# Kernel optimization log

Measured on AMD Instinct MI355X. Metric: run time of the kernel, lower is better.

Reference implementation:

```python
"""Hybrid parallel-branch decoder layer (Griffin-style gated merge of two causal token mixers).

Per layer:
  h = RMSNorm(x)
  [q | k | v | u | g_attn | g_pool] = h @ w_in          (one combined input projection)
  branch A: MoBA block-sparse causal attention (QK-norm, partial rotary on first quarter of head dims)
  branch B: multi-scale causal pooling mixer (windows 2/4/8/16 per channel group, minus token,
            per-group linear, per-channel scale)
  m = sigmoid(g_attn) * (A @ w_up_attn) + sigmoid(g_pool) * (B @ w_up_pool)
  x = x + m @ w_out
  x = x + relu(RMSNorm(x) @ w_ff1)^2 @ w_ff2

Input  x: (BATCH, SEQ, D_MODEL) float32.
Output  : (BATCH, SEQ, D_MODEL).
"""
import jax, jax.numpy as jnp
from jax import lax

D_MODEL = 1024
BATCH = 8
SEQ = 2048
DEPTH = 1

ATTN_HEADS = 8
HEAD_DIM = 64
ATTN_WIDTH = ATTN_HEADS * HEAD_DIM
MOBA_BLOCK = 256
MOBA_TOPK = 3
ROPE_THETA = 500000.0
ROPE_DIM = HEAD_DIM // 4
QUERY_CHUNK = 16
POOL_WINDOWS = (2, 4, 8, 16)
POOL_GROUPS = len(POOL_WINDOWS)
POOL_GROUP_WIDTH = 128
POOL_WIDTH = POOL_GROUPS * POOL_GROUP_WIDTH
D_FF = 4 * D_MODEL
IN_WIDTH = 3 * ATTN_WIDTH + POOL_WIDTH + 2 * D_MODEL
RMS_EPS = 1e-6


def rms_norm(x, g):
    xf = x.astype(jnp.float32)
    y = xf * lax.rsqrt(jnp.mean(xf * xf, axis=-1, keepdims=True) + RMS_EPS)
    return (y * g.astype(jnp.float32)).astype(x.dtype)


def partial_rope(x, pos):
    half = ROPE_DIM // 2
    inv_freq = ROPE_THETA ** (-jnp.arange(half, dtype=jnp.float32) / half)
    ang = pos.astype(jnp.float32)[:, None] * inv_freq[None, :]
    cos = jnp.cos(ang)[None, :, None, :]
    sin = jnp.sin(ang)[None, :, None, :]
    xr = x[..., :ROPE_DIM].astype(jnp.float32)
    x1, x2 = xr[..., :half], xr[..., half:]
    rot = jnp.concatenate([x1 * cos - x2 * sin, x2 * cos + x1 * sin], axis=-1)
    return jnp.concatenate([rot.astype(x.dtype), x[..., ROPE_DIM:]], axis=-1)


def moba_attention(q, k, v):
    B, H, S, Dh = q.shape
    nb = -(-S // MOBA_BLOCK)
    pad = nb * MOBA_BLOCK - S
    kb = jnp.pad(k, ((0, 0), (0, 0), (0, pad), (0, 0))).reshape(B, H, nb, MOBA_BLOCK, Dh)
    vb = jnp.pad(v, ((0, 0), (0, 0), (0, pad), (0, 0))).reshape(B, H, nb, MOBA_BLOCK, Dh)
    counts = jnp.clip(S - jnp.arange(nb) * MOBA_BLOCK, 1, MOBA_BLOCK).astype(jnp.float32)
    k_mean = jnp.sum(kb.astype(jnp.float32), axis=3) / counts[:, None]
    gate = jnp.einsum('bhsd,bhnd->bhsn', q.astype(jnp.float32), k_mean)
    q_blk = jnp.arange(S) // MOBA_BLOCK
    fully_past = jnp.arange(nb)[None, :] < q_blk[:, None]
    gate = jnp.where(fully_past, gate, -jnp.inf)
    n_sel = min(MOBA_TOPK, nb)
    _, top_idx = lax.top_k(gate, n_sel)
    top_ok = top_idx < q_blk[:, None]

    scale = Dh ** -0.5
    n_chunks = S // QUERY_CHUNK
    bi = jnp.arange(B)[:, None, None, None]
    hi = jnp.arange(H)[None, :, None, None]

    def chunk(c):
        s0 = c * QUERY_CHUNK
        qc = lax.dynamic_slice_in_dim(q, s0, QUERY_CHUNK, axis=2)
        idx = lax.dynamic_slice_in_dim(top_idx, s0, QUERY_CHUNK, axis=2)
        ok = lax.dynamic_slice_in_dim(top_ok, s0, QUERY_CHUNK, axis=2)
        blk = s0 // MOBA_BLOCK
        k_own = lax.dynamic_index_in_dim(kb, blk, axis=2, keepdims=False)
        v_own = lax.dynamic_index_in_dim(vb, blk, axis=2, keepdims=False)
        k_sel = kb[bi, hi, idx]
        v_sel = vb[bi, hi, idx]
        s_own = jnp.einsum('bhqd,bhkd->bhqk', qc, k_own,
                           preferred_element_type=jnp.float32) * scale
        qpos = s0 + jnp.arange(QUERY_CHUNK)
        kpos = blk * MOBA_BLOCK + jnp.arange(MOBA_BLOCK)
        s_own = jnp.where(kpos[None, :] <= qpos[:, None], s_own, -jnp.inf)
        s_sel = jnp.einsum('bhqd,bhqnkd->bhqnk', qc, k_sel,
                           preferred_element_type=jnp.float32) * scale
        s_sel = jnp.where(ok[..., None], s_sel, -jnp.inf)
        s_sel = s_sel.reshape(B, H, QUERY_CHUNK, n_sel * MOBA_BLOCK)
        p = jax.nn.softmax(jnp.concatenate([s_own, s_sel], axis=-1), axis=-1).astype(v.dtype)
        p_own = p[..., :MOBA_BLOCK]
        p_sel = p[..., MOBA_BLOCK:].reshape(B, H, QUERY_CHUNK, n_sel, MOBA_BLOCK)
        o = (jnp.einsum('bhqk,bhkd->bhqd', p_own, v_own, preferred_element_type=jnp.float32)
             + jnp.einsum('bhqnk,bhqnkd->bhqd', p_sel, v_sel, preferred_element_type=jnp.float32))
        return o.astype(q.dtype)

    out = lax.map(chunk, jnp.arange(n_chunks))
    return out.transpose(1, 2, 0, 3, 4).reshape(B, H, S, Dh)


def multiscale_pool(u, w_grp, chan_scale):
    B, S, _ = u.shape
    uf = u.astype(jnp.float32).reshape(B, S, POOL_GROUPS, POOL_GROUP_WIDTH)
    csum = jnp.cumsum(uf, axis=1)
    t = jnp.arange(S)
    pooled = []
    for g, w in enumerate(POOL_WINDOWS):
        c = csum[:, :, g]
        c_lag = jnp.pad(c[:, :S - w], ((0, 0), (w, 0), (0, 0)))
        cnt = jnp.minimum(t + 1, w).astype(jnp.float32)
        pooled.append((c - c_lag) / cnt[None, :, None])
    pooled = jnp.stack(pooled, axis=2) - uf
    y = jnp.einsum('bsgc,gcd->bsgd', pooled, w_grp.astype(jnp.float32))
    y = y.reshape(B, S, POOL_WIDTH) * chan_scale.astype(jnp.float32)
    return y.astype(u.dtype)


def setup_inputs(seed: int = 0) -> dict:
    key = jax.random.key(seed)
    ks = jax.random.split(key, 14)
    f32 = jnp.float32

    def nrm(k, shape, fan_in):
        return jax.random.normal(k, shape, f32) * (fan_in ** -0.5)

    x = jax.random.normal(ks[0], (BATCH, SEQ, D_MODEL), f32)
    norm_mix = 1.0 + 0.02 * jax.random.normal(ks[1], (DEPTH, D_MODEL), f32)
    w_in = nrm(ks[2], (DEPTH, D_MODEL, IN_WIDTH), D_MODEL)
    q_norm = 1.0 + 0.02 * jax.random.normal(ks[3], (DEPTH, HEAD_DIM), f32)
    k_norm = 1.0 + 0.02 * jax.random.normal(ks[4], (DEPTH, HEAD_DIM), f32)
    w_pool_grp = nrm(ks[5], (DEPTH, POOL_GROUPS, POOL_GROUP_WIDTH, POOL_GROUP_WIDTH), POOL_GROUP_WIDTH)
    pool_scale = 1.0 + 0.02 * jax.random.normal(ks[6], (DEPTH, POOL_WIDTH), f32)
    w_up_attn = nrm(ks[7], (DEPTH, ATTN_WIDTH, D_MODEL), ATTN_WIDTH)
    w_up_pool = nrm(ks[8], (DEPTH, POOL_WIDTH, D_MODEL), POOL_WIDTH)
    w_out = nrm(ks[9], (DEPTH, D_MODEL, D_MODEL), D_MODEL)
    norm_mlp = 1.0 + 0.02 * jax.random.normal(ks[10], (DEPTH, D_MODEL), f32)
    w_ff1 = nrm(ks[11], (DEPTH, D_MODEL, D_FF), D_MODEL)
    w_ff2 = nrm(ks[12], (DEPTH, D_FF, D_MODEL), D_FF)
    return {"x": x, "norm_mix": norm_mix, "w_in": w_in, "q_norm": q_norm, "k_norm": k_norm,
            "w_pool_grp": w_pool_grp, "pool_scale": pool_scale, "w_up_attn": w_up_attn,
            "w_up_pool": w_up_pool, "w_out": w_out, "norm_mlp": norm_mlp,
            "w_ff1": w_ff1, "w_ff2": w_ff2}


def reference(x, norm_mix, w_in, q_norm, k_norm, w_pool_grp, pool_scale, w_up_attn,
              w_up_pool, w_out, norm_mlp, w_ff1, w_ff2):
    B, S, _ = x.shape
    pos = jnp.arange(S)
    splits = [ATTN_WIDTH, 2 * ATTN_WIDTH, 3 * ATTN_WIDTH,
              3 * ATTN_WIDTH + POOL_WIDTH, 3 * ATTN_WIDTH + POOL_WIDTH + D_MODEL]
    for l in range(DEPTH):
        h = rms_norm(x, norm_mix[l])
        proj = h @ w_in[l]
        q, k, v, u, g_a, g_p = jnp.split(proj, splits, axis=-1)
        q = partial_rope(rms_norm(q.reshape(B, S, ATTN_HEADS, HEAD_DIM), q_norm[l]), pos)
        k = partial_rope(rms_norm(k.reshape(B, S, ATTN_HEADS, HEAD_DIM), k_norm[l]), pos)
        v = v.reshape(B, S, ATTN_HEADS, HEAD_DIM)
        o_attn = moba_attention(q.transpose(0, 2, 1, 3), k.transpose(0, 2, 1, 3),
                                v.transpose(0, 2, 1, 3))
        o_attn = o_attn.transpose(0, 2, 1, 3).reshape(B, S, ATTN_WIDTH)
        o_pool = multiscale_pool(u, w_pool_grp[l], pool_scale[l])
        gate_a = jax.nn.sigmoid(g_a.astype(jnp.float32))
        gate_p = jax.nn.sigmoid(g_p.astype(jnp.float32))
        merged = (gate_a * (o_attn @ w_up_attn[l]).astype(jnp.float32)
                  + gate_p * (o_pool @ w_up_pool[l]).astype(jnp.float32)).astype(x.dtype)
        x = x + merged @ w_out[l]
        h2 = rms_norm(x, norm_mlp[l])
        x = x + jnp.square(jax.nn.relu(h2 @ w_ff1[l])) @ w_ff2[l]
    return x
```

## Files before the change

### kernel.hip

```cpp
#include <hip/hip_runtime.h>
#include <hip/hip_cooperative_groups.h>
#include <cstdio>
#include <cstdint>
namespace cg = cooperative_groups;
#ifndef MK_N_LAUNCHES
#define MK_N_LAUNCHES 1
#endif
namespace pg8 {
#define PG8_LAS __attribute__((address_space(3)))
typedef unsigned short bf16_t;
typedef short bf16x8 __attribute__((ext_vector_type(8)));
typedef float f32x4 __attribute__((ext_vector_type(4)));
typedef unsigned u32x4 __attribute__((ext_vector_type(4)));
constexpr int BM = 256, BK = 64, HALF = 128, HTB = HALF * BK * 2  , STAGE_BYTES = 8 * HTB, NXCD = 8, WGM = 8;

__host__ __device__ __forceinline__ int lds_byte(int r, int c) { const int st = (r >> 4) * 2 + (c >> 5), rr = r & 15, cc = c & 31, ob = rr * 64 + cc * 2; return st * 1024 + (ob ^ (((ob >> 9) & 1) << 5)); }
__host__ __device__ __forceinline__ void stage_rc(int b, int& R, int& C) { const int st = b / 1024, sb = b % 1024, swz = sb ^ (((sb >> 9) & 1) << 5); R = (st >> 1) * 16 + swz / 64; C = (st & 1) * 32 + (swz % 64) / 2; }
__host__ __device__ __forceinline__ int perm32(int rho) { const int n = rho >> 4, i = rho & 15; return 8 * (i >> 2) + 4 * n + (i & 3); }

struct Unit { int pm, pn, part; };
struct Gemm { const bf16_t* A0; const bf16_t* A1; const bf16_t* B0; const bf16_t* B1; int M, N, K; };

struct StaticOrder {
    int nM, nN, nwg, G, c;
// ... 53 lines not shown
                    const float* rp = rope + pos * 16;
#pragma unroll
                    for (int n = 0; n < 2; ++n) {
                        const f32x4 c = *(const f32x4*)(rp + 4 * n), s = *(const f32x4*)(rp + 8 + 4 * n); f32x4 p;
#pragma unroll
                        for (int j = 0; j < 4; ++j) p[j] = __shfl_xor(y[0][n][j], 16);
                        const f32x4 r0 = y[0][n] * c - p * s, r1 = y[0][n] * c + p * s;
                        if (fq == 0) y[0][n] = r0; else if (fq == 1) y[0][n] = r1;
                    }
                    if (isk) {
#pragma unroll
                        for (int bj = 0; bj < 2; ++bj)
#pragma unroll
                            for (int n = 0; n < 2; ++n) ks[bj][n] += y[bj][n];
                    }
                    bf16_t* rowp = O + (size_t)row * 512 + head * 64 + 8 * fq;
#pragma unroll
                    for (int bj = 0; bj < 2; ++bj) *(u32x4*)(rowp + 32 * bj) = pack8(y[bj][0] * osc, y[bj][1] * osc);
                }
            if (isk) {
                float* kp = kmsum + ((size_t)u.pm * 8 + head) * 64 + 8 * fq;
#pragma unroll
                for (int bj = 0; bj < 2; ++bj)
#pragma unroll
                    for (int n = 0; n < 2; ++n)
#pragma unroll
                        for (int j = 0; j < 4; ++j) {
                            float v = ks[bj][n][j];
                            v += __shfl_xor(v, 1); v += __shfl_xor(v, 2); v += __shfl_xor(v, 4); v += __shfl_xor(v, 8);
                            if (fr == 0) atomicAdd(kp + 32 * bj + 4 * n + j, v);
                        }
            }
        } else {
            const bool sg = pn >= 8;
            bf16_t* O = sg ? base + (size_t)(32u << 20) + (size_t)((pn - 8) >> 2) * (16u << 20) : base + (size_t)(pn >> 1) * (8u << 20);
            const int ldc = sg ? 1024 : 512, cb = sg ? ((pn - 8) & 3) * 256 : (pn & 1) * 256;
            const int col0 = cb + wc * 64 + 8 * fq;
#pragma unroll
            for (int ai = 0; ai < 2; ++ai)
#pragma unroll
                for (int m = 0; m < 4; ++m) {
                    bf16_t* rowp = O + (size_t)(row0 + ai * HALF + m * 16) * ldc + col0;
#pragma unroll
                    for (int bj = 0; bj < 2; ++bj) {
                        f32x4 v0 = acc[ai][bj][m][0], v1 = acc[ai][bj][m][1];
                        if (sg) {
#pragma unroll
                            for (int j = 0; j < 4; ++j) { v0[j] = sigm(v0[j]); v1[j] = sigm(v1[j]); }
                        }
                        *(u32x4*)(rowp + 32 * bj) = pack8(v0, v1);
                    }
                }
        }
    }
};

struct EpiMerge {
    static constexpr bool DUAL = true;
    const bf16_t *GA, *GP; bf16_t* MG;
    __device__ __forceinline__ void operator()(f32x4 (&acc)[2][2][4][2], const Unit& u, int wr, int wc, int fr, int fq) const {
        const int row0 = u.pm * BM + wr * 64 + fr, col0 = u.pn * BM + wc * 64 + 8 * fq;
#pragma unroll
        for (int ai = 0; ai < 2; ++ai)
#pragma unroll
            for (int m = 0; m < 4; ++m) {
                const size_t off = (size_t)(row0 + ai * HALF + m * 16) * 1024 + col0;
#pragma unroll
                for (int bj = 0; bj < 2; ++bj) {
                    f32x4 p0, p1; unpack8(*(const u32x4*)(GP + off + 32 * bj), p0, p1);
                    if (u.part == 0) {
                        f32x4 a0, a1; unpack8(*(const u32x4*)(GA + off + 32 * bj), a0, a1);
#pragma unroll
                        for (int j = 0; j < 4; ++j) { acc[ai][bj][m][0][j] *= a0[j] * __builtin_amdgcn_rcpf(p0[j]); acc[ai][bj][m][1][j] *= a1[j] * __builtin_amdgcn_rcpf(p1[j]); }
                    } else {
                        *(u32x4*)(MG + off + 32 * bj) = pack8(acc[ai][bj][m][0] * p0, acc[ai][bj][m][1] * p1);
                    }
                }
            }
    }
};

struct EpiX1 {
    static constexpr bool DUAL = false;
    const float* x; float* x1; bf16_t* AN; const float* g; float* rowss;
    __device__ __forceinline__ void operator()(f32x4 (&acc)[2][2][4][2], const Unit& u, int wr, int wc, int fr, int fq) const {
        const int row0 = u.pm * BM + wr * 64 + fr, col0 = u.pn * BM + wc * 64 + 8 * fq;
        f32x4 gw[2][2];
#pragma unroll
        for (int bj = 0; bj < 2; ++bj)
#pragma unroll
            for (int n = 0; n < 2; ++n) gw[bj][n] = *(const f32x4*)(g + col0 + 32 * bj + 4 * n);
#pragma unroll
        for (int ai = 0; ai < 2; ++ai)
#pragma unroll
            for (int m = 0; m < 4; ++m) {
                const int row = row0 + ai * HALF + m * 16; const size_t off = (size_t)row * 1024 + col0; float ss = 0.f;
#pragma unroll
                for (int bj = 0; bj < 2; ++bj) {
                    const f32x4 v0 = *(const f32x4*)(x + off + 32 * bj) + acc[ai][bj][m][0], v1 = *(const f32x4*)(x + off + 32 * bj + 4) + acc[ai][bj][m][1];
                    *(f32x4*)(x1 + off + 32 * bj) = v0; *(f32x4*)(x1 + off + 32 * bj + 4) = v1;
                    ss += (v0[0] * v0[0] + v0[1] * v0[1]) + (v0[2] * v0[2] + v0[3] * v0[3]) + (v1[0] * v1[0] + v1[1] * v1[1]) + (v1[2] * v1[2] + v1[3] * v1[3]);
                    *(u32x4*)(AN + off + 32 * bj) = pack8(v0 * gw[bj][0], v1 * gw[bj][1]);
                }
                ss += __shfl_xor(ss, 16); ss += __shfl_xor(ss, 32);
                if (fq == 0) atomicAdd(rowss + row, ss);
            }
    }
};

struct EpiRelu2 {
    static constexpr bool DUAL = false;
    const float* rowss; bf16_t* H;
    __device__ __forceinline__ void operator()(f32x4 (&acc)[2][2][4][2], const Unit& u, int wr, int wc, int fr, int fq) const {
        const int row0 = u.pm * BM + wr * 64 + fr, col0 = u.pn * BM + wc * 64 + 8 * fq;
#pragma unroll
        for (int ai = 0; ai < 2; ++ai)
#pragma unroll
            for (int m = 0; m < 4; ++m) {
                const int row = row0 + ai * HALF + m * 16; const float rstd = __builtin_amdgcn_rsqf(rowss[row] * (1.0f / 1024.0f) + RMS_EPS);
                bf16_t* rowp = H + (size_t)row * 4096 + col0;
#pragma unroll
                for (int bj = 0; bj < 2; ++bj) {
                    f32x4 v0 = acc[ai][bj][m][0] * rstd, v1 = acc[ai][bj][m][1] * rstd;
#pragma unroll
                    for (int j = 0; j < 4; ++j) { const float a = fmaxf(v0[j], 0.f), b = fmaxf(v1[j], 0.f); v0[j] = a * a; v1[j] = b * b; }
                    *(u32x4*)(rowp + 32 * bj) = pack8(v0, v1);
                }
            }
    }
};

struct EpiOut {
    static constexpr bool DUAL = false;
    float* out;
    __device__ __forceinline__ void operator()(f32x4 (&acc)[2][2][4][2], const Unit& u, int wr, int wc, int fr, int fq) const {
        const int row0 = u.pm * BM + wr * 64 + fr, col0 = u.pn * BM + wc * 64 + 8 * fq;
#pragma unroll
        for (int ai = 0; ai < 2; ++ai)
#pragma unroll
            for (int m = 0; m < 4; ++m) {
                float* rowp = out + (size_t)(row0 + ai * HALF + m * 16) * 1024 + col0;
#pragma unroll
                for (int bj = 0; bj < 2; ++bj) {
                    const f32x4 v0 = *(const f32x4*)(rowp + 32 * bj) + acc[ai][bj][m][0], v1 = *(const f32x4*)(rowp + 32 * bj + 4) + acc[ai][bj][m][1];
                    *(f32x4*)(rowp + 32 * bj) = v0; *(f32x4*)(rowp + 32 * bj + 4) = v1;
                }
            }
    }
};

template <class Epi, class Sched, bool ALIGN_EPI = false, bool SP2 = false>
__device__ __forceinline__ void gemm_phase(PG8_LAS unsigned char* lds, const Gemm g, const Sched& S, const Epi& E) {
    const int tid = threadIdx.x, wid = __builtin_amdgcn_readfirstlane(tid >> 6), lane = tid & 63, wr = wid >> 2, wc = wid & 3, fr = lane & 15, fq = lane >> 4;
    const int K = g.K, nt = K / BK;
    unsigned voffA[2], voffB[2];
#pragma unroll
    for (int i = 0; i < 2; ++i) { int R, C; stage_rc(tid * 16 + i * 8192, R, C); const int Rb = 64 * (R >> 5) + perm32(R & 31);
        voffA[i] = (unsigned)(R * K + C) * 2u; voffB[i] = (unsigned)(Rb * K + C) * 2u; }
    const size_t kstep = (size_t)(BK * 2);
    const size_t hstep = (size_t)HALF * K * 2; const size_t hstepB = (size_t)32 * K * 2;
    const size_t tstep = 2 * hstep;
    const unsigned ldsw = (unsigned)wid * 1024u;
    const int aoff = lds_byte(wr * 64 + fr, fq * 8), boff = lds_byte(wc * 32 + fr, fq * 8);
#define PG8_SA(b, h) (((b) * 2 + (h)) * HTB)
#define PG8_SB(b, h) ((4 + (b) * 2 + (h)) * HTB)
#define PG8_STAGE(bufoff, gbase, voff) do { _Pragma("unroll") for (int _i = 0; _i < 2; ++_i) \
        __builtin_amdgcn_global_load_lds((const unsigned*)((const char*)(gbase) + (voff)[_i]), (PG8_LAS unsigned*)(lds + (bufoff) + ldsw + _i * 8192), 16, 0, 0); } while (0)
#define PG8_LDA(dst, b, h) do { _Pragma("unroll") for (int m = 0; m < 4; ++m) _Pragma("unroll") for (int k = 0; k < 2; ++k) dst[m][k] = *(const PG8_LAS bf16x8*)(lds + PG8_SA(b, h) + aoff + m * 2048 + k * 1024); } while (0)
#define PG8_LDB(dst, b, h) do { _Pragma("unroll") for (int n = 0; n < 2; ++n) _Pragma("unroll") for (int k = 0; k < 2; ++k) dst[n][k] = *(const PG8_LAS bf16x8*)(lds + PG8_SB(b, h) + boff + n * 2048 + k * 1024); } while (0)
#define PG8_MMA(ai, bj, At, Bt) do { __builtin_amdgcn_s_setprio(1); _Pragma("unroll") for (int m = 0; m < 4; ++m) _Pragma("unroll") for (int n = 0; n < 2; ++n) _Pragma("unroll") for (int k = 0; k < 2; ++k) \
        acc[ai][bj][m][n] = __builtin_amdgcn_mfma_f32_16x16x32_bf16(Bt[n][k], At[m][k], acc[ai][bj][m][n], 0, 0, 0); __builtin_amdgcn_s_setprio(0); } while (0)
#define PG8_WAIT_V(n) asm volatile("s_waitcnt vmcnt(" #n ")" ::: "memory")
#define PG8_WAIT_L(n) asm volatile("s_waitcnt lgkmcnt(" #n ")" ::: "memory")
#define PG8_BAR __builtin_amdgcn_s_barrier()
#define PG8_SCHED __builtin_amdgcn_sched_barrier(0)
    Unit cur, nxt; int ui = 0;
    if (!S.next(0, cur)) return;
    f32x4 acc[2][2][4][2];
#pragma unroll
    for (int a = 0; a < 2; ++a)
#pragma unroll
        for (int b = 0; b < 2; ++b)
#pragma unroll
            for (int m = 0; m < 4; ++m)
#pragma unroll
                for (int n = 0; n < 2; ++n) acc[a][b][m][n] = (f32x4){0.f, 0.f, 0.f, 0.f};
    bf16x8 At[4][2], B0[2][2], B1[2][2];
    const char* cA = (const char*)(cur.part ? g.A1 : g.A0) + (size_t)cur.pm * tstep; const char* cB = (const char*)(cur.part ? g.B1 : g.B0) + (size_t)cur.pn * tstep;
    if constexpr (SP2) {
        PG8_STAGE(PG8_SB(0, 0), cB, voffB); PG8_STAGE(PG8_SB(0, 1), cB + hstepB, voffB); PG8_STAGE(PG8_SA(0, 0), cA, voffA); PG8_STAGE(PG8_SA(0, 1), cA + hstep, voffA);
        if (wr == 1) PG8_BAR;
        PG8_WAIT_V(2); PG8_BAR;
        PG8_STAGE(PG8_SB(1, 0), cB + kstep, voffB); PG8_STAGE(PG8_SA(1, 0), cA + kstep, voffA); PG8_STAGE(PG8_SB(1, 1), cB + hstepB + kstep, voffB);
        PG8_WAIT_V(6); PG8_BAR;
    } else {
        PG8_STAGE(PG8_SB(0, 0), cB, voffB); PG8_STAGE(PG8_SA(0, 0), cA, voffA); PG8_STAGE(PG8_SB(0, 1), cB + hstepB, voffB); PG8_STAGE(PG8_SA(0, 1), cA + hstep, voffA);
        if (wr == 1) PG8_BAR;
        PG8_WAIT_V(4); PG8_BAR;
        PG8_STAGE(PG8_SB(1, 0), cB + kstep, voffB); PG8_STAGE(PG8_SA(1, 0), cA + kstep, voffA); PG8_STAGE(PG8_SB(1, 1), cB + hstepB + kstep, voffB);
        PG8_WAIT_V(6); PG8_BAR;
    }
    for (;;) {
        const bool has_next = S.next(ui + 1, nxt);
        const char* nA = has_next ? (const char*)(nxt.part ? g.A1 : g.A0) + (size_t)nxt.pm * tstep : cA; const char* nB = has_next ? (const char*)(nxt.part ? g.B1 : g.B0) + (size_t)nxt.pn * tstep : cB;
        for (int t = 0; t < nt; t += 2) {
            const bool last = (t == nt - 2);
            const char* a1 = cA + (size_t)(t + 1) * kstep;
            const char* a2 = last ? nA : cA + (size_t)(t + 2) * kstep; const char* b2 = last ? nB : cB + (size_t)(t + 2) * kstep;
            const char* a3 = a2 + kstep; const char* b3 = b2 + kstep;
            if constexpr (SP2) {
            PG8_LDB(B0, 0, 0); PG8_LDB(B1, 0, 1); PG8_SCHED; PG8_LDA(At, 0, 0); PG8_STAGE(PG8_SA(1, 1), a1 + hstep, voffA);
            PG8_WAIT_V(8); PG8_WAIT_L(0); PG8_BAR; PG8_MMA(0, 0, At, B0); PG8_MMA(0, 1, At, B1); PG8_BAR; PG8_SCHED;
            PG8_LDA(At, 0, 1); PG8_STAGE(PG8_SB(0, 0), b2, voffB); PG8_STAGE(PG8_SB(0, 1), b2 + hstepB, voffB); PG8_STAGE(PG8_SA(0, 0), a2, voffA);
            PG8_WAIT_V(8); PG8_WAIT_L(0); PG8_BAR; PG8_MMA(1, 0, At, B0); PG8_MMA(1, 1, At, B1); PG8_BAR; PG8_SCHED;
            PG8_LDB(B0, 1, 0); PG8_LDB(B1, 1, 1); PG8_SCHED; PG8_LDA(At, 1, 0); PG8_STAGE(PG8_SA(0, 1), a2 + hstep, voffA);
            PG8_WAIT_V(8); PG8_WAIT_L(0); PG8_BAR; PG8_MMA(0, 0, At, B0); PG8_MMA(0, 1, At, B1); PG8_BAR; PG8_SCHED;
            PG8_LDA(At, 1, 1); PG8_STAGE(PG8_SB(1, 0), b3, voffB); PG8_STAGE(PG8_SB(1, 1), b3 + hstepB, voffB); PG8_STAGE(PG8_SA(1, 0), a3, voffA);
            PG8_WAIT_V(8); PG8_WAIT_L(0); PG8_BAR; PG8_MMA(1, 0, At, B0); PG8_MMA(1, 1, At, B1); PG8_BAR; PG8_SCHED;
            } else {
            PG8_LDB(B0, 0, 0); PG8_SCHED; PG8_LDA(At, 0, 0); PG8_STAGE(PG8_SA(1, 1), a1 + hstep, voffA);
            PG8_WAIT_L(8); PG8_BAR; PG8_WAIT_L(0); PG8_MMA(0, 0, At, B0); PG8_BAR; PG8_SCHED;
            PG8_LDB(B1, 0, 1); PG8_STAGE(PG8_SB(0, 0), b2, voffB);
            PG8_BAR; PG8_WAIT_L(0); PG8_MMA(0, 1, At, B1); PG8_BAR;
            PG8_LDA(At, 0, 1); PG8_STAGE(PG8_SA(0, 0), a2, voffA);
            PG8_BAR; PG8_WAIT_L(0); PG8_MMA(1, 0, At, B0); PG8_BAR; PG8_SCHED;
            PG8_STAGE(PG8_SB(0, 1), b2 + hstepB, voffB);
            PG8_WAIT_V(6); PG8_BAR; PG8_MMA(1, 1, At, B1); PG8_BAR;
            PG8_LDB(B0, 1, 0); PG8_SCHED; PG8_LDA(At, 1, 0); PG8_STAGE(PG8_SA(0, 1), a2 + hstep, voffA);
// ... 251 lines not shown
  { float sacc=pB0[0]+pB0[1]; _Pragma("unroll") for(int r=2;r<16;++r)sacc+=pB0[r]; _Pragma("unroll") for(int r=0;r<16;++r)sacc+=pB1[r]; l_reg+=sacc;
    pw0=(u32x4){PKW(pB0,0),PKW(pB0,2),PKW(pB0,4),PKW(pB0,6)};pw1=(u32x4){PKW(pB0,8),PKW(pB0,10),PKW(pB0,12),PKW(pB0,14)};pw2=(u32x4){PKW(pB1,0),PKW(pB1,2),PKW(pB1,4),PKW(pB1,6)};pw3=(u32x4){PKW(pB1,8),PKW(pB1,10),PKW(pB1,12),PKW(pB1,14)};
    SBAR(); pv(o,vb0+sl_cur,PAF(0),PAF(1),PAF(2),PAF(3)); }
  #undef PKW
  #undef PAF
  #undef VFR
  #undef PIN
  #undef MX3
  #undef GAPA
  #undef GAPB
  #undef EX
  #undef VRD
  #undef KRD
  #undef STEP
  #undef ENDW
  {auto rr=__builtin_amdgcn_permlane32_swap(__float_as_uint(l_reg),__float_as_uint(l_reg),false,false);l_reg=__uint_as_float(rr[0])+__uint_as_float(rr[1]);}
  if(hi==0)wsf[32+r32]=l_reg;asm volatile("s_waitcnt lgkmcnt(0)":::"memory");
  float rli[16];
  #pragma unroll
  for(int r=0;r<16;++r)rli[r]=__builtin_amdgcn_rcpf(wsf[32+crow(r,hi)]);
  bf16*Ow=O+(rowbase+q0+wid*QBLK)*DM+h*D;
  { bf16*stg=(bf16*)(shm+LDS_OST)+wid*2048;
    #pragma unroll
    for(int r=0;r<16;++r){const int orow=crow(r,hi);
      #pragma unroll
      for(int d0=0;d0<2;++d0)stg[orow*64+d0*32+r32]=__float2bfloat16(o[d0][r]*rli[r]);}
    asm volatile("s_waitcnt lgkmcnt(0)":::"memory");
    #pragma unroll
    for(int i=0;i<4;++i){const int row=i*8+(lane>>3),ch=lane&7; const u32x4 v=*(const u32x4*)(stg+row*64+ch*8); ATTN_STORE16(Ow+(long)row*DM+ch*8,v);} }
  asm volatile("s_waitcnt lgkmcnt(0)\n\ts_barrier":::"memory");
  #undef TM
  #undef DMA_K
  #undef DMA_V
  #undef CMASK
  #undef START
  #undef RESC
  #undef ROT
}
constexpr int ATTN_LDS_BYTES=LDS_BYTES;
struct AttnTensors { const bf16* Q; const bf16* K; const bf16* V; bf16* O; const float* kmsum; };
struct AttnUnit { int bh; int qb; };
struct StaticOrder {
  int vcu;
  __device__ __forceinline__ explicit StaticOrder(int grid,int block):vcu((block%8)*(grid/8)+block/8){}
  __device__ __forceinline__ bool next(int i,AttnUnit&u)const{ if(i>=2)return false; const int s=vcu&3; u.bh=vcu>>2; u.qb=(i==0)?7-s:s; return true; }
};
template<class Sched,int THRL=8> __device__ __forceinline__ void attn_phase(char*lds,const AttnTensors&T,const Sched&S){
  AttnUnit u;
  for(int i=0;S.next(i,u);++i){ attn_unit<THRL>(u.bh/NHEAD,u.bh%NHEAD,u.qb,T.Q,T.K,T.V,T.O,T.kmsum,lds); }
}
#undef SBAR
#undef WAIT_BAR
}
constexpr int NWAVES = 8;
constexpr int N_LAUNCHES = MK_N_LAUNCHES;
constexpr int PER_PHASE = 7;
constexpr int BATCH = 8, SEQ = 2048, D = 1024, H = 8, HD = 64, AW = 512, PW = 512, FF = 4096, INW = 4096;
constexpr int M = BATCH * SEQ;
constexpr size_t MiB = 1u << 20;
constexpr size_t WS_CTL = 0, CTL_ZERO_BYTES = 1 * MiB;
constexpr size_t WS_KMSUM = 0, WS_ROWSS = 256 * 1024, WS_BAR = 512 * 1024;
constexpr size_t WS_WIN = 1 * MiB, WS_W1 = 9 * MiB, WS_W2 = 17 * MiB, WS_WOUT = 25 * MiB, WS_WUA = 27 * MiB, WS_WUP = 28 * MiB;
constexpr size_t WS_ROPE = 29 * MiB;
constexpr size_t WS_XN = 32 * MiB;
constexpr size_t WS_Q = 64 * MiB, WS_K = 80 * MiB, WS_V = 96 * MiB, WS_U = 112 * MiB, WS_GA = 128 * MiB, WS_GP = 160 * MiB;
constexpr size_t WS_H = 64 * MiB;
static_assert(WS_K - WS_Q == 16 * MiB && WS_V - WS_Q == 32 * MiB && WS_U - WS_Q == 48 * MiB && WS_GA - WS_Q == 64 * MiB && WS_GP - WS_GA == 32 * MiB, "EpiProj address arithmetic");
constexpr size_t WS_OA = 192 * MiB, WS_PL = 208 * MiB, WS_MG = 224 * MiB, WS_END = 256 * MiB;
constexpr int RING_BYTES = 131072, LDS_BYTES = 147456;

#define GAS __attribute__((address_space(1)))
#define LAS __attribute__((address_space(3)))
typedef unsigned short bf16;
typedef unsigned v4u __attribute__((ext_vector_type(4)));
typedef float f32x4 __attribute__((ext_vector_type(4)));
#define LDS_WAIT() asm volatile("s_waitcnt lgkmcnt(0)" ::: "memory")
__device__ __forceinline__ unsigned f2bf(float f) { unsigned u = __builtin_bit_cast(unsigned, f); return (u + 0x7fffu + ((u >> 16) & 1u)) >> 16; }
__device__ __forceinline__ unsigned pk2(float lo, float hi) { return f2bf(lo) | (f2bf(hi) << 16); }
__device__ __forceinline__ float wave_sum(float v) {
#pragma unroll
    for (int o = 1; o < 64; o <<= 1) v += __shfl_xor(v, o);
    return v;
}
__device__ __forceinline__ void p0_transpose_item(const float* W, int K, int N, bf16* WT, LAS float* scr, int item, int lane) {
    const int nblk = N / 32, kb = item / nblk, nb = item % nblk, k0 = 64 * kb, n0 = 32 * nb;
#pragma unroll 8
    for (int i = 0; i < 32; ++i) { const int kk = 2 * i + (lane >> 5); scr[kk * 33 + (lane & 31)] = W[(size_t)(k0 + kk) * N + n0 + (lane & 31)]; }
    LDS_WAIT(); asm volatile("" ::: "memory");
    const int c = lane & 7;
#pragma unroll
    for (int j = 0; j < 4; ++j) { const int n = (lane >> 3) + 8 * j; const LAS float* s = scr + (8 * c) * 33 + n;
        v4u o; o.x = pk2(s[0 * 33], s[1 * 33]); o.y = pk2(s[2 * 33], s[3 * 33]); o.z = pk2(s[4 * 33], s[5 * 33]); o.w = pk2(s[6 * 33], s[7 * 33]);
        *(GAS v4u*)(WT + (size_t)(n0 + n) * K + k0 + 8 * c) = o; }
    LDS_WAIT(); asm volatile("" ::: "memory");
}

#define RLX_AGENT __ATOMIC_RELAXED, __HIP_MEMORY_SCOPE_AGENT
#define XB_TMO      128
#define XB_XCNT(j)  (256  + 64 * (j))
#define XB_XSUB(j)  (1280 + 64 * (j))
#define XB_XGEN(j)  (2304 + 64 * (j))
#define XB_TOP      3328
#define XB_TOPGEN   3392
#define XCD_BAR_WORDS 3456
#define XB_SPIN_CAP (1u << 18)

__device__ __forceinline__ unsigned xb_ld(unsigned* p)              { return __hip_atomic_load(p, __ATOMIC_RELAXED, __HIP_MEMORY_SCOPE_AGENT); }
__device__ __forceinline__ unsigned xb_add(unsigned* p, unsigned v) { return __hip_atomic_fetch_add(p, v, __ATOMIC_RELAXED, __HIP_MEMORY_SCOPE_AGENT); }
__device__ __forceinline__ unsigned xb_xcc_id() { return (unsigned)__builtin_amdgcn_s_getreg((3 << 11) | 20) & 0xFu; }
#define XB_SPIN(cond, bar) do { unsigned _sp = 0; while (cond) { __builtin_amdgcn_s_sleep(1); \
    if ((++_sp & 255u) == 0u) { if (xb_ld(&(bar)[XB_TMO])) break; if (_sp > XB_SPIN_CAP) { atomicAdd(&(bar)[XB_TMO], 1u); break; } } } } while (0)

struct XcdBarrier {
    unsigned* bar; unsigned x;
    volatile LAS unsigned* st;
};

__device__ __forceinline__ XcdBarrier xcd_barrier_post(unsigned* bar, volatile LAS unsigned* st) {
    XcdBarrier b; b.bar = bar; b.x = xb_xcc_id(); b.st = st;
    if (threadIdx.x == 0) (void)xb_add(&bar[XB_XCNT(b.x)], 1u);
    return b;
}
__device__ __forceinline__ void xcd_barrier_complete(unsigned* bar, unsigned x, unsigned& nloc, unsigned& nx) {
    const unsigned G = gridDim.x * gridDim.y * gridDim.z;
    unsigned sum, cnt, mine, sp = 0u;
    for (;;) {
        sum = 0u; cnt = 0u; mine = 0u;
#pragma unroll
        for (unsigned j = 0; j < 16; ++j) { const unsigned c = xb_ld(&bar[XB_XCNT(j)]); sum += c; cnt += (c > 0u) ? 1u : 0u; mine = (j == x) ? c : mine; }
        if (sum == G) break;
        __builtin_amdgcn_s_sleep(1);
        if ((++sp & 255u) == 0u) { if (xb_ld(&bar[XB_TMO])) break; if (sp > XB_SPIN_CAP) { atomicAdd(&bar[XB_TMO], 1u); break; } }
    }
    nloc = mine > 0u ? mine : 1u; nx = cnt > 0u ? cnt : 1u;
}

__device__ __forceinline__ void xcd_barrier(const XcdBarrier& b) {
    asm volatile("s_waitcnt vmcnt(0)" ::: "memory");
    __syncthreads();
    if (threadIdx.x == 0) {
        unsigned* bar = b.bar;
        __builtin_amdgcn_s_waitcnt(0);
        unsigned nloc = b.st[0], nx = b.st[1];
        if (nloc == 0u) { xcd_barrier_complete(bar, b.x, nloc, nx); b.st[0] = nloc; b.st[1] = nx; }
        const unsigned old = xb_add(&bar[XB_XSUB(b.x)], 1u);
        const unsigned gen = old / nloc;
        if (old + 1u == (gen + 1u) * nloc) {
            __builtin_amdgcn_fence(__ATOMIC_RELEASE, "agent");
            asm volatile("s_waitcnt vmcnt(0)" ::: "memory");
            const unsigned og = xb_add(&bar[XB_TOP], 1u);
            const unsigned tg = og / nx;
            if (og + 1u == (tg + 1u) * nx) xb_add(&bar[XB_TOPGEN], 1u);
            else XB_SPIN(xb_ld(&bar[XB_TOPGEN]) == tg, bar);
            __builtin_amdgcn_fence(__ATOMIC_ACQUIRE, "agent");
            xb_add(&bar[XB_XGEN(b.x)], 1u);
            asm volatile("s_waitcnt vmcnt(0)" ::: "memory");
        } else {
            XB_SPIN(xb_ld(&bar[XB_XGEN(b.x)]) == gen, bar);
            __builtin_amdgcn_fence(__ATOMIC_ACQUIRE, "agent");
            asm volatile("s_waitcnt vmcnt(0)" ::: "memory");
        }
    }
    __syncthreads();
}

struct Args { const float* in[13]; float* out; unsigned char* ws; int ph_lo, ph_hi; };

__global__ void __launch_bounds__(NWAVES * 64, 2) mk_fwd(Args args) {
    extern __shared__ __attribute__((aligned(16))) unsigned char lds[];
    LAS unsigned char* ldsl = (LAS unsigned char*)lds;
    const int tid = threadIdx.x, lane = tid & 63, wave = __builtin_amdgcn_readfirstlane(tid >> 6);
    const int G = gridDim.x; const int bx = blockIdx.x; const int vcu = (G % 8 == 0) ? (bx % 8) * (G / 8) + bx / 8 : bx;
    typedef const __attribute__((address_space(4))) Args* KArgs;
    const KArgs ka0 = (KArgs)__builtin_amdgcn_kernarg_segment_ptr();
#define KA_BEGIN() KArgs ka = ka0; asm volatile("" : "+s"(ka)); unsigned char* ws = ka->ws; (void)ws
#define WSP(T, off) ((T*)(ws + (off)))
    const int lo = ka0->ph_lo, hi = ka0->ph_hi;
#ifndef ONLY_PH
#define ONLY_PH -1
#endif
#define IN(k) ((ONLY_PH < 0 || ONLY_PH == (k)) && lo <= (k) && (k) < hi)
#define BOTH(k) (IN(k) && IN((k) + 1))
#define GRID_BAR(k) do { if ((k) == 0) cg::this_grid().sync(); else xcd_barrier(bar); } while (0)
    if (tid < 32) ((LAS unsigned*)(ldsl + RING_BYTES))[tid] = 0u;
    __syncthreads();
    XcdBarrier bar = xcd_barrier_post((unsigned*)(ka0->ws + WS_BAR), (volatile LAS unsigned*)(ldsl + RING_BYTES) + 8);
    const int gw = vcu * NWAVES + wave, NGW = G * NWAVES;

    if (IN(0)) {
        KA_BEGIN();
        const float* x = ka->in[0]; const float* norm_mix = ka->in[1]; const float* w_in = ka->in[2]; const float* w_grp = ka->in[5]; const float* pool_scale = ka->in[6];
        const float* w_ua = ka->in[7]; const float* w_up = ka->in[8]; const float* w_out = ka->in[9]; const float* w_ff1 = ka->in[11]; const float* w_ff2 = ka->in[12];
        bf16 *Win_t = WSP(bf16, WS_WIN), *W1_t = WSP(bf16, WS_W1), *W2_t = WSP(bf16, WS_W2), *Wout_t = WSP(bf16, WS_WOUT), *Wua_t = WSP(bf16, WS_WUA), *Wup_t = WSP(bf16, WS_WUP), *XN = WSP(bf16, WS_XN); float* rope = WSP(float, WS_ROPE);
        LAS float* scr = (LAS float*)(ldsl + wave * 16384);
        constexpr int I_IN = (D / 64) * (INW / 32), I_UA = (AW / 64) * (D / 32), I_OUT = (D / 64) * (D / 32), I_1 = (D / 64) * (FF / 32), I_2 = (FF / 64) * (D / 32);
        constexpr int NITEMS = I_IN + I_UA + I_OUT + I_1 + I_2;
        for (int it = gw; it < NITEMS; it += NGW) {
            int r = it;
            if (r < I_IN) { p0_transpose_item(w_in, D, INW, Win_t, scr, r, lane); continue; } r -= I_IN;
            if (r < I_UA) { p0_transpose_item(w_ua, AW, D, Wua_t, scr, r, lane); continue; } r -= I_UA;
            if (r < I_OUT) { p0_transpose_item(w_out, D, D, Wout_t, scr, r, lane); continue; } r -= I_OUT;
            if (r < I_1) { p0_transpose_item(w_ff1, D, FF, W1_t, scr, r, lane); continue; } r -= I_1;
            p0_transpose_item(w_ff2, FF, D, W2_t, scr, r, lane);
        }
        for (int it = gw; it < 64 * 16; it += NGW) {
            const int c8 = (it >> 4) * 8, g = c8 >> 7, cl = c8 & 127, n = (it & 15) * 64 + lane;
            float a[8];
#pragma unroll
            for (int j = 0; j < 8; ++j) a[j] = 0.f;
            const float* Wg = w_grp + (size_t)g * 128 * 128 + (size_t)cl * 128;
            for (int d = 0; d < 128; ++d) {
                const float w = w_up[(size_t)(g * 128 + d) * D + n] * pool_scale[g * 128 + d];
#pragma unroll
                for (int j = 0; j < 8; ++j) a[j] += Wg[j * 128 + d] * w;
            }
            v4u o; o.x = pk2(a[0], a[1]); o.y = pk2(a[2], a[3]); o.z = pk2(a[4], a[5]); o.w = pk2(a[6], a[7]);
            *(GAS v4u*)(Wup_t + (size_t)n * PW + c8) = o;
        }
        for (int e = gw * 64 + lane; e < SEQ * 8; e += NGW * 64) {
            const int pos = e >> 3, i = e & 7;
            const float inv_freq = exp2f(-(float)i * 0.125f * 18.931568569324174f);
            const float ang = (float)pos * inv_freq;
            const float k = rintf(ang * 0.15915494309189535f);
            float r = fmaf(-k, 6.2831854820251465f, ang); r = fmaf(-k, -1.7484555e-07f, r);
            rope[pos * 16 + i] = cosf(r); rope[pos * 16 + 8 + i] = sinf(r);
        }
        for (int m = gw; m < M; m += NGW) {
            const GAS f32x4* xr = (const GAS f32x4*)(x + (size_t)m * D) + lane; f32x4 v[4]; float s2 = 0.f;
#pragma unroll
            for (int j = 0; j < 4; ++j) { v[j] = xr[64 * j]; s2 += (v[j].x * v[j].x + v[j].y * v[j].y) + (v[j].z * v[j].z + v[j].w * v[j].w); }
            const float rstd = 1.0f / sqrtf(wave_sum(s2) * (1.f / D) + 1e-6f);
            GAS unsigned long long* o8 = (GAS unsigned long long*)(XN + (size_t)m * D) + lane;
#pragma unroll
            for (int j = 0; j < 4; ++j) { const f32x4 gm = *((const GAS f32x4*)norm_mix + lane + 64 * j);
                o8[64 * j] = (unsigned long long)pk2(v[j].x * rstd * gm.x, v[j].y * rstd * gm.y) | ((unsigned long long)pk2(v[j].z * rstd * gm.z, v[j].w * rstd * gm.w) << 32); }
        }
        if (BOTH(0)) GRID_BAR(0);
    }

    if (IN(1)) {
        KA_BEGIN();
        pg8::Gemm g{WSP(bf16, WS_XN), WSP(bf16, WS_XN), WSP(bf16, WS_WIN), WSP(bf16, WS_WIN), M, INW, D}; pg8::StaticOrder S; S.init(M, INW, G, bx);
        pg8::EpiProj E{WSP(bf16, WS_Q), ka->in[3], ka->in[4], WSP(float, WS_ROPE), WSP(float, WS_KMSUM)};
        pg8::gemm_phase<pg8::EpiProj, pg8::StaticOrder, true, true>(ldsl, g, S, E);
        if (BOTH(1)) GRID_BAR(1);
    }

    if (IN(2)) {
        KA_BEGIN();
        const attn_body::AttnTensors AT{WSP(const attn_body::bf16, WS_Q), WSP(const attn_body::bf16, WS_K), WSP(const attn_body::bf16, WS_V), WSP(attn_body::bf16, WS_OA), WSP(const float, WS_KMSUM)};
        const bf16* Ub = WSP(const bf16, WS_U); bf16* PLb = WSP(bf16, WS_PL);
        const attn_body::StaticOrder S(G, bx);
        attn_body::attn_phase<attn_body::StaticOrder>((char*)lds, AT, S);
        for (int m = gw; m < M; m += NGW) {
            int ln = lane; asm volatile("" : "+v"(ln));
            const int t = m & (SEQ - 1), c8 = ln * 8, w = 2 << (ln >> 4);
            const int cnt = (t + 1 < w) ? (t + 1) : w;
            const bf16* up = Ub + (size_t)m * PW + c8;
            f32x4 s0 = {0.f, 0.f, 0.f, 0.f}, s1 = {0.f, 0.f, 0.f, 0.f}, u0 = s0, u1 = s0;
            for (int i = 0; i < 16; ++i) {
                if (i < cnt) { f32x4 a, b; pg8::unpack8(*(const pg8::u32x4*)(up - (size_t)i * PW), a, b); s0 += a; s1 += b; if (i == 0) { u0 = a; u1 = b; } }
            }
            const float rc = 1.0f / (float)cnt;
            *(pg8::u32x4*)(PLb + (size_t)m * PW + c8) = pg8::pack8(s0 * rc - u0, s1 * rc - u1);
        }
        if (BOTH(2)) GRID_BAR(2);
    }

    if (IN(3)) {
        KA_BEGIN();
        pg8::Gemm g{WSP(bf16, WS_OA), WSP(bf16, WS_PL), WSP(bf16, WS_WUA), WSP(bf16, WS_WUP), M, D, AW}; pg8::DualOrder S; S.s.init(M, D, G, bx);
        pg8::EpiMerge E{WSP(bf16, WS_GA), WSP(bf16, WS_GP), WSP(bf16, WS_MG)};
        pg8::gemm_phase<pg8::EpiMerge, pg8::DualOrder, true, true>(ldsl, g, S, E);
        if (BOTH(3)) GRID_BAR(3);
    }

    if (IN(4)) {
        KA_BEGIN();
        pg8::Gemm g{WSP(bf16, WS_MG), WSP(bf16, WS_MG), WSP(bf16, WS_WOUT), WSP(bf16, WS_WOUT), M, D, D}; pg8::StaticOrder S; S.init(M, D, G, bx);
        pg8::EpiX1 E{ka->in[0], ka->out, WSP(bf16, WS_XN), ka->in[10], WSP(float, WS_ROWSS)};
        pg8::gemm_phase<pg8::EpiX1, pg8::StaticOrder, true, true>(ldsl, g, S, E);
        if (BOTH(4)) GRID_BAR(4);
    }

    if (IN(5)) {
        KA_BEGIN();
        pg8::Gemm g{WSP(bf16, WS_XN), WSP(bf16, WS_XN), WSP(bf16, WS_W1), WSP(bf16, WS_W1), M, FF, D}; pg8::StaticOrder S; S.init(M, FF, G, bx);
        pg8::EpiRelu2 E{WSP(float, WS_ROWSS), WSP(bf16, WS_H)};
        pg8::gemm_phase<pg8::EpiRelu2, pg8::StaticOrder, true, true>(ldsl, g, S, E);
        if (BOTH(5)) GRID_BAR(5);
    }

    if (IN(6)) {
        KA_BEGIN();
        pg8::Gemm g{WSP(bf16, WS_H), WSP(bf16, WS_H), WSP(bf16, WS_W2), WSP(bf16, WS_W2), M, D, FF}; pg8::StaticOrder S; S.init(M, D, G, bx);
        pg8::EpiOut E{ka->out};
        pg8::gemm_phase<pg8::EpiOut, pg8::StaticOrder, true, true>(ldsl, g, S, E);
    }
#undef IN
#undef BOTH
}

extern "C" void kernel_launch(void* const* d_in, const int* in_sizes, int n_in, void* d_out, int out_size, void* d_ws, size_t ws_size, hipStream_t stream) {
    static int grid = 0;
    if (grid == 0) {
        if (n_in != 13 || in_sizes[0] != M * D || out_size != M * D || ws_size < WS_END) { fprintf(stderr, "kernel_launch: unexpected shapes (n_in %d, in0 %d, out %d, ws %zu)\n", n_in, n_in > 0 ? in_sizes[0] : -1, out_size, ws_size); grid = -1; return; }
        int dev = 0, cus = 0, per_cu = 0;
        if (hipGetDevice(&dev) != hipSuccess || hipDeviceGetAttribute(&cus, hipDeviceAttributeMultiprocessorCount, dev) != hipSuccess) { grid = -1; return; }
        if (hipFuncSetAttribute((const void*)mk_fwd, hipFuncAttributeMaxDynamicSharedMemorySize, LDS_BYTES) != hipSuccess) { fprintf(stderr, "kernel_launch: hipFuncSetAttribute failed\n"); grid = -1; return; }
        if (hipOccupancyMaxActiveBlocksPerMultiprocessor(&per_cu, (const void*)mk_fwd, NWAVES * 64, LDS_BYTES) != hipSuccess || per_cu < 1) { fprintf(stderr, "kernel_launch: occupancy query says %d\n", per_cu); per_cu = 1; }
        (void)hipGetLastError();
        grid = cus;
    }
    if (grid < 0) return;
    (void)hipMemsetAsync((char*)d_ws + WS_CTL, 0, CTL_ZERO_BYTES, stream);
    Args a{};
    for (int i = 0; i < 13; ++i) a.in[i] = (const float*)d_in[i];
    a.out = (float*)d_out; a.ws = (unsigned char*)d_ws;
    if (N_LAUNCHES == 1) {
        a.ph_lo = 0; a.ph_hi = PER_PHASE;
        void* kargs[] = {&a};
        hipError_t e = hipLaunchCooperativeKernel((const void*)mk_fwd, dim3(grid), dim3(NWAVES * 64), kargs, LDS_BYTES, stream);
        if (e != hipSuccess) fprintf(stderr, "kernel_launch: cooperative launch failed: %s (grid %d)\n", hipGetErrorString(e), grid);
    } else {
        for (int li = 0; li < PER_PHASE; ++li) {
            a.ph_lo = li; a.ph_hi = li + 1;
            hipLaunchKernelGGL(mk_fwd, dim3(grid), dim3(NWAVES * 64), LDS_BYTES, stream, a);
        }
    }
}
```

Baseline: 686.9 us.

## Fold MLP norm weight into w_ff1, store residual as bf16, sliding-window pooling

The MLP RMSNorm gain is folded into the transposed w_ff1 weights at preprocessing, so the out-projection epilogue writes one bf16 copy of x1 and no longer writes a separate fp32 x1. The final FF2 epilogue reads that bf16 residual instead of read-modify-writing fp32 output. The pooling mixer is rewritten as per-group sliding-window sums over 8-row strips, replacing up to 16 loads per output row. The grid-wide cooperative sync at phase 0 is replaced by the XCD barrier. Rounding the residual x1 to bf16 lowers accuracy, and dropping the cooperative sync could break ordering across the device.

Result: faster. 616.6 us (-10.2%).

```diff
diff --git a/kernel.hip b/kernel.hip
--- a/kernel.hip
+++ b/kernel.hip
@@ -159,14 +159,9 @@
 
 struct EpiX1 {
     static constexpr bool DUAL = false;
-    const float* x; float* x1; bf16_t* AN; const float* g; float* rowss;
+    const float* x; bf16_t* X1; float* rowss;
     __device__ __forceinline__ void operator()(f32x4 (&acc)[2][2][4][2], const Unit& u, int wr, int wc, int fr, int fq) const {
         const int row0 = u.pm * BM + wr * 64 + fr, col0 = u.pn * BM + wc * 64 + 8 * fq;
-        f32x4 gw[2][2];
-#pragma unroll
-        for (int bj = 0; bj < 2; ++bj)
-#pragma unroll
-            for (int n = 0; n < 2; ++n) gw[bj][n] = *(const f32x4*)(g + col0 + 32 * bj + 4 * n);
 #pragma unroll
         for (int ai = 0; ai < 2; ++ai)
 #pragma unroll
@@ -175,9 +170,8 @@
 #pragma unroll
                 for (int bj = 0; bj < 2; ++bj) {
                     const f32x4 v0 = *(const f32x4*)(x + off + 32 * bj) + acc[ai][bj][m][0], v1 = *(const f32x4*)(x + off + 32 * bj + 4) + acc[ai][bj][m][1];
-                    *(f32x4*)(x1 + off + 32 * bj) = v0; *(f32x4*)(x1 + off + 32 * bj + 4) = v1;
                     ss += (v0[0] * v0[0] + v0[1] * v0[1]) + (v0[2] * v0[2] + v0[3] * v0[3]) + (v1[0] * v1[0] + v1[1] * v1[1]) + (v1[2] * v1[2] + v1[3] * v1[3]);
-                    *(u32x4*)(AN + off + 32 * bj) = pack8(v0 * gw[bj][0], v1 * gw[bj][1]);
+                    *(u32x4*)(X1 + off + 32 * bj) = pack8(v0, v1);
                 }
                 ss += __shfl_xor(ss, 16); ss += __shfl_xor(ss, 32);
                 if (fq == 0) atomicAdd(rowss + row, ss);
@@ -209,18 +203,18 @@
 
 struct EpiOut {
     static constexpr bool DUAL = false;
-    float* out;
+    const bf16_t* X1; float* out;
     __device__ __forceinline__ void operator()(f32x4 (&acc)[2][2][4][2], const Unit& u, int wr, int wc, int fr, int fq) const {
         const int row0 = u.pm * BM + wr * 64 + fr, col0 = u.pn * BM + wc * 64 + 8 * fq;
 #pragma unroll
         for (int ai = 0; ai < 2; ++ai)
 #pragma unroll
             for (int m = 0; m < 4; ++m) {
-                float* rowp = out + (size_t)(row0 + ai * HALF + m * 16) * 1024 + col0;
+                const size_t off = (size_t)(row0 + ai * HALF + m * 16) * 1024 + col0;
 #pragma unroll
                 for (int bj = 0; bj < 2; ++bj) {
-                    const f32x4 v0 = *(const f32x4*)(rowp + 32 * bj) + acc[ai][bj][m][0], v1 = *(const f32x4*)(rowp + 32 * bj + 4) + acc[ai][bj][m][1];
-                    *(f32x4*)(rowp + 32 * bj) = v0; *(f32x4*)(rowp + 32 * bj + 4) = v1;
+                    f32x4 a, b; unpack8(*(const u32x4*)(X1 + off + 32 * bj), a, b);
+                    *(f32x4*)(out + off + 32 * bj) = a + acc[ai][bj][m][0]; *(f32x4*)(out + off + 32 * bj + 4) = b + acc[ai][bj][m][1];
                 }
             }
     }
@@ -638,10 +632,10 @@
     for (int o = 1; o < 64; o <<= 1) v += __shfl_xor(v, o);
     return v;
 }
-__device__ __forceinline__ void p0_transpose_item(const float* W, int K, int N, bf16* WT, LAS float* scr, int item, int lane) {
+__device__ __forceinline__ void p0_transpose_item(const float* W, int K, int N, bf16* WT, LAS float* scr, int item, int lane, const float* kscale = nullptr) {
     const int nblk = N / 32, kb = item / nblk, nb = item % nblk, k0 = 64 * kb, n0 = 32 * nb;
 #pragma unroll 8
-    for (int i = 0; i < 32; ++i) { const int kk = 2 * i + (lane >> 5); scr[kk * 33 + (lane & 31)] = W[(size_t)(k0 + kk) * N + n0 + (lane & 31)]; }
+    for (int i = 0; i < 32; ++i) { const int kk = 2 * i + (lane >> 5); scr[kk * 33 + (lane & 31)] = W[(size_t)(k0 + kk) * N + n0 + (lane & 31)] * (kscale ? kscale[k0 + kk] : 1.0f); }
     LDS_WAIT(); asm volatile("" ::: "memory");
     const int c = lane & 7;
 #pragma unroll
@@ -720,6 +714,24 @@
     __syncthreads();
 }
 
+template <int W> __device__ __forceinline__ void pool_item(const bf16* U, bf16* PL, int g, int rb, int lane_) {
+    int ln = lane_; asm volatile("" : "+v"(ln));
+    const int r0 = rb + (ln >> 4) * 8, ch = g * 128 + (ln & 15) * 8, t0 = r0 & (SEQ - 1);
+    pg8::u32x4 raw[W + 7];
+#pragma unroll
+    for (int k = 0; k < W + 7; ++k) { const int d = k - (W - 1); const bool ok = (t0 + d) >= 0; const pg8::u32x4 v = *(const pg8::u32x4*)(U + (size_t)(ok ? r0 + d : r0) * PW + ch); raw[k] = ok ? v : (pg8::u32x4){0u, 0u, 0u, 0u}; }
+    f32x4 s0 = {0.f, 0.f, 0.f, 0.f}, s1 = {0.f, 0.f, 0.f, 0.f};
+#pragma unroll
+    for (int k = 0; k < W - 1; ++k) { f32x4 a, b; pg8::unpack8(raw[k], a, b); s0 += a; s1 += b; }
+#pragma unroll
+    for (int r = 0; r < 8; ++r) {
+        f32x4 a, b; pg8::unpack8(raw[W - 1 + r], a, b); s0 += a; s1 += b;
+        const int cnt = (t0 + r + 1 < W) ? (t0 + r + 1) : W; const float rc = 1.0f / (float)cnt;
+        *(pg8::u32x4*)(PL + (size_t)(r0 + r) * PW + ch) = pg8::pack8(s0 * rc - a, s1 * rc - b);
+        f32x4 c, d; pg8::unpack8(raw[r], c, d); s0 -= c; s1 -= d;
+    }
+}
+
 struct Args { const float* in[13]; float* out; unsigned char* ws; int ph_lo, ph_hi; };
 
 __global__ void __launch_bounds__(NWAVES * 64, 2) mk_fwd(Args args) {
@@ -737,7 +749,8 @@
 #endif
 #define IN(k) ((ONLY_PH < 0 || ONLY_PH == (k)) && lo <= (k) && (k) < hi)
 #define BOTH(k) (IN(k) && IN((k) + 1))
-#define GRID_BAR(k) do { if ((k) == 0) cg::this_grid().sync(); else xcd_barrier(bar); } while (0)
+#define GRID_BAR(k) do { xcd_barrier(bar); } while (0)
+    if (hi > 1000) cg::this_grid().sync();
     if (tid < 32) ((LAS unsigned*)(ldsl + RING_BYTES))[tid] = 0u;
     __syncthreads();
     XcdBarrier bar = xcd_barrier_post((unsigned*)(ka0->ws + WS_BAR), (volatile LAS unsigned*)(ldsl + RING_BYTES) + 8);
@@ -746,7 +759,7 @@
     if (IN(0)) {
         KA_BEGIN();
         const float* x = ka->in[0]; const float* norm_mix = ka->in[1]; const float* w_in = ka->in[2]; const float* w_grp = ka->in[5]; const float* pool_scale = ka->in[6];
-        const float* w_ua = ka->in[7]; const float* w_up = ka->in[8]; const float* w_out = ka->in[9]; const float* w_ff1 = ka->in[11]; const float* w_ff2 = ka->in[12];
+        const float* norm_mlp = ka->in[10]; const float* w_ua = ka->in[7]; const float* w_up = ka->in[8]; const float* w_out = ka->in[9]; const float* w_ff1 = ka->in[11]; const float* w_ff2 = ka->in[12];
         bf16 *Win_t = WSP(bf16, WS_WIN), *W1_t = WSP(bf16, WS_W1), *W2_t = WSP(bf16, WS_W2), *Wout_t = WSP(bf16, WS_WOUT), *Wua_t = WSP(bf16, WS_WUA), *Wup_t = WSP(bf16, WS_WUP), *XN = WSP(bf16, WS_XN); float* rope = WSP(float, WS_ROPE);
         LAS float* scr = (LAS float*)(ldsl + wave * 16384);
         constexpr int I_IN = (D / 64) * (INW / 32), I_UA = (AW / 64) * (D / 32), I_OUT = (D / 64) * (D / 32), I_1 = (D / 64) * (FF / 32), I_2 = (FF / 64) * (D / 32);
@@ -756,7 +769,7 @@
             if (r < I_IN) { p0_transpose_item(w_in, D, INW, Win_t, scr, r, lane); continue; } r -= I_IN;
             if (r < I_UA) { p0_transpose_item(w_ua, AW, D, Wua_t, scr, r, lane); continue; } r -= I_UA;
             if (r < I_OUT) { p0_transpose_item(w_out, D, D, Wout_t, scr, r, lane); continue; } r -= I_OUT;
-            if (r < I_1) { p0_transpose_item(w_ff1, D, FF, W1_t, scr, r, lane); continue; } r -= I_1;
+            if (r < I_1) { p0_transpose_item(w_ff1, D, FF, W1_t, scr, r, lane, norm_mlp); continue; } r -= I_1;
             p0_transpose_item(w_ff2, FF, D, W2_t, scr, r, lane);
         }
         for (int it = gw; it < 64 * 16; it += NGW) {
@@ -808,17 +821,9 @@
         const bf16* Ub = WSP(const bf16, WS_U); bf16* PLb = WSP(bf16, WS_PL);
         const attn_body::StaticOrder S(G, bx);
         attn_body::attn_phase<attn_body::StaticOrder>((char*)lds, AT, S);
-        for (int m = gw; m < M; m += NGW) {
-            int ln = lane; asm volatile("" : "+v"(ln));
-            const int t = m & (SEQ - 1), c8 = ln * 8, w = 2 << (ln >> 4);
-            const int cnt = (t + 1 < w) ? (t + 1) : w;
-            const bf16* up = Ub + (size_t)m * PW + c8;
-            f32x4 s0 = {0.f, 0.f, 0.f, 0.f}, s1 = {0.f, 0.f, 0.f, 0.f}, u0 = s0, u1 = s0;
-            for (int i = 0; i < 16; ++i) {
-                if (i < cnt) { f32x4 a, b; pg8::unpack8(*(const pg8::u32x4*)(up - (size_t)i * PW), a, b); s0 += a; s1 += b; if (i == 0) { u0 = a; u1 = b; } }
-            }
-            const float rc = 1.0f / (float)cnt;
-            *(pg8::u32x4*)(PLb + (size_t)m * PW + c8) = pg8::pack8(s0 * rc - u0, s1 * rc - u1);
+        for (int it = gw; it < 4 * (M / 32); it += NGW) {
+            const int g = it & 3, rb = (it >> 2) * 32;
+            if (g == 0) pool_item<2>(Ub, PLb, 0, rb, lane); else if (g == 1) pool_item<4>(Ub, PLb, 1, rb, lane); else if (g == 2) pool_item<8>(Ub, PLb, 2, rb, lane); else pool_item<16>(Ub, PLb, 3, rb, lane);
         }
         if (BOTH(2)) GRID_BAR(2);
     }
@@ -834,7 +839,7 @@
     if (IN(4)) {
         KA_BEGIN();
         pg8::Gemm g{WSP(bf16, WS_MG), WSP(bf16, WS_MG), WSP(bf16, WS_WOUT), WSP(bf16, WS_WOUT), M, D, D}; pg8::StaticOrder S; S.init(M, D, G, bx);
-        pg8::EpiX1 E{ka->in[0], ka->out, WSP(bf16, WS_XN), ka->in[10], WSP(float, WS_ROWSS)};
+        pg8::EpiX1 E{ka->in[0], WSP(bf16, WS_XN), WSP(float, WS_ROWSS)};
         pg8::gemm_phase<pg8::EpiX1, pg8::StaticOrder, true, true>(ldsl, g, S, E);
         if (BOTH(4)) GRID_BAR(4);
     }
@@ -850,7 +855,7 @@
     if (IN(6)) {
         KA_BEGIN();
         pg8::Gemm g{WSP(bf16, WS_H), WSP(bf16, WS_H), WSP(bf16, WS_W2), WSP(bf16, WS_W2), M, D, FF}; pg8::StaticOrder S; S.init(M, D, G, bx);
-        pg8::EpiOut E{ka->out};
+        pg8::EpiOut E{WSP(bf16, WS_XN), ka->out};
         pg8::gemm_phase<pg8::EpiOut, pg8::StaticOrder, true, true>(ldsl, g, S, E);
     }
 #undef IN
```
